# Kernel optimization log

Measured on AMD Instinct MI355X. Metric: run time of the kernel, lower is better.

## Reference

```python
import math
import jax, jax.numpy as jnp
from jax import lax

D_MODEL = 1024
BATCH = 8
SEQ = 4096
DEPTH = 4
DEC_BATCH = 8
DEC_SEQ = 64
PAST_LEN = 4096

CHUNK = 64
N_HEADS = 16
N_KV_HEADS = 2
HEAD_DIM = 64
GQA_GROUP = N_HEADS // N_KV_HEADS
QKV_DIM = (N_HEADS + 2 * N_KV_HEADS) * HEAD_DIM
WINDOW = 128
WIN_CHUNKS = WINDOW // CHUNK
ROPE_THETA = 10000.0
SSM_GROUP = 16
SSM_GROUPS = D_MODEL // SSM_GROUP
SSM_STATE = 64
D_FF = -(-8 * D_MODEL // (3 * 256)) * 256
N_ATTN_LAYERS = (DEPTH + 1) // 2
N_SSM_LAYERS = DEPTH // 2
DN_ALPHA = (2.0 * DEPTH) ** 0.25
DN_BETA = (8.0 * DEPTH) ** -0.25
LN_EPS = 1e-5
NEG_INF = -1e30


def layer_norm(x, g, b):
    xf = x.astype(jnp.float32)
    mu = xf.mean(-1, keepdims=True)
    var = jnp.square(xf - mu).mean(-1, keepdims=True)
    y = (xf - mu) * lax.rsqrt(var + LN_EPS) * g.astype(jnp.float32) + b.astype(jnp.float32)
    return y.astype(x.dtype)


def rope(x, pos):
    half = HEAD_DIM // 2
    inv = ROPE_THETA ** (-jnp.arange(half, dtype=jnp.float32) / half)
    ang = pos.astype(jnp.float32)[:, None] * inv[None, :]
    cos = jnp.cos(ang)[None, :, None, :]
    sin = jnp.sin(ang)[None, :, None, :]
    xf = x.astype(jnp.float32)
    x1, x2 = xf[..., :half], xf[..., half:]
    return jnp.concatenate([x1 * cos - x2 * sin, x2 * cos + x1 * sin], axis=-1).astype(x.dtype)


def sink_softmax(s, sink):
    m = jnp.maximum(s.max(-1, keepdims=True), sink)
    e = jnp.exp(s - m)
    return e / (e.sum(-1, keepdims=True) + jnp.exp(sink - m))


def qkv_proj(x, w_qkv, b_qkv, pos):
    B, T, _ = x.shape
    qkv = x @ w_qkv + b_qkv
    nq = N_HEADS * HEAD_DIM
    nk = N_KV_HEADS * HEAD_DIM
    q = rope(qkv[..., :nq].reshape(B, T, N_HEADS, HEAD_DIM), pos)
    k = rope(qkv[..., nq:nq + nk].reshape(B, T, N_KV_HEADS, HEAD_DIM), pos)
    v = qkv[..., nq + nk:].reshape(B, T, N_KV_HEADS, HEAD_DIM)
    return q.reshape(B, T, N_KV_HEADS, GQA_GROUP, HEAD_DIM), k, v


def attn_prompt(x, w_qkv, b_qkv, sinks, w_o, b_o):
    B, S, _ = x.shape
    NC = S // CHUNK
    q, k, v = qkv_proj(x, w_qkv, b_qkv, jnp.arange(S))
    pad = ((0, 0), (WIN_CHUNKS * CHUNK, 0), (0, 0), (0, 0))
    kc = jnp.pad(k, pad).reshape(B, NC + WIN_CHUNKS, CHUNK, N_KV_HEADS, HEAD_DIM)
    vc = jnp.pad(v, pad).reshape(B, NC + WIN_CHUNKS, CHUNK, N_KV_HEADS, HEAD_DIM)
    kb = jnp.concatenate([kc[:, j:j + NC] for j in range(WIN_CHUNKS + 1)], axis=2)
    vb = jnp.concatenate([vc[:, j:j + NC] for j in range(WIN_CHUNKS + 1)], axis=2)
    key_pos = (jnp.arange(NC)[:, None] - WIN_CHUNKS) * CHUNK + jnp.arange((WIN_CHUNKS + 1) * CHUNK)[None, :]
    qb = q.reshape(B, NC, CHUNK, N_KV_HEADS, GQA_GROUP, HEAD_DIM)
    s = jnp.einsum('bnqkgd,bnpkd->bnkgqp', qb, kb).astype(jnp.float32) * (HEAD_DIM ** -0.5)
    s = jnp.where((key_pos >= 0)[None, :, None, None, None, :], s, NEG_INF)
    p = sink_softmax(s, sinks.astype(jnp.float32).reshape(1, 1, N_KV_HEADS, GQA_GROUP, 1, 1))
    o = jnp.einsum('bnkgqp,bnpkd->bnqkgd', p.astype(vb.dtype), vb).reshape(B, S, N_HEADS * HEAD_DIM)
    y = o @ w_o + b_o
    return y, k[:, S - WINDOW:], v[:, S - WINDOW:]


def attn_sample(x, ck, cv, w_qkv, b_qkv, sinks, w_o, b_o):
    B, T, _ = x.shape
    R = ck.shape[1]
    q, k, v = qkv_proj(x, w_qkv, b_qkv, PAST_LEN + jnp.arange(T))
    kk = jnp.concatenate([ck.astype(k.dtype), k], axis=1)
    vv = jnp.concatenate([cv.astype(v.dtype), v], axis=1)
    s = jnp.einsum('btkgd,bpkd->bkgtp', q, kk).astype(jnp.float32) * (HEAD_DIM ** -0.5)
    p = sink_softmax(s, sinks.astype(jnp.float32).reshape(1, N_KV_HEADS, GQA_GROUP, 1, 1))
    o = jnp.einsum('bkgtp,bpkd->btkgd', p.astype(vv.dtype), vv).reshape(B, T, N_HEADS * HEAD_DIM)
    y = o @ w_o + b_o
    return y, kk[:, -R:], vv[:, -R:]


def s5_discretize(log_dt, a_re, a_im, b_re, b_im, c_re, c_im):
    dt = jnp.exp(log_dt.astype(jnp.float32))[:, None]
    a = lax.complex(a_re.astype(jnp.float32), a_im.astype(jnp.float32))
    a_bar = jnp.exp(dt * a)
    bmat = lax.complex(b_re.astype(jnp.float32), b_im.astype(jnp.float32))
    b_bar = ((a_bar - 1.0) / a)[..., None] * bmat
    c = lax.complex(c_re.astype(jnp.float32), c_im.astype(jnp.float32))
    return a_bar, b_bar, c


def _lin_combine(e1, e2):
    a1, b1 = e1
    a2, b2 = e2
    return a1 * a2, a2 * b1 + b2


def s5_block_scan(u, s0, a_bar, b_bar, c):
    bu = jnp.einsum('gpc,blgc->blgp', b_bar, u.astype(jnp.complex64))
    bu = bu.at[:, 0].add(a_bar * s0)
    a = jnp.broadcast_to(a_bar, bu.shape)
    _, s = lax.associative_scan(_lin_combine, (a, bu), axis=1)
    y = jnp.einsum('gcp,blgp->blgc', c, s).real
    return y, s[:, -1]


def s5_glu(x, u, y, d, w_glu, b_glu):
    B, T, _ = x.shape
    y = y.reshape(B, T, D_MODEL) + d.astype(jnp.float32) * u
    z = jax.nn.gelu(y)
    gv = z @ w_glu.astype(jnp.float32) + b_glu.astype(jnp.float32)
    return (gv[..., :D_MODEL] * jax.nn.sigmoid(gv[..., D_MODEL:])).astype(x.dtype)


def ssm_prompt(x, w_in, b_in, log_dt, a_re, a_im, b_re, b_im, c_re, c_im, d, w_glu, b_glu):
    B, S, _ = x.shape
    NC = S // CHUNK
    a_bar, b_bar, c = s5_discretize(log_dt, a_re, a_im, b_re, b_im, c_re, c_im)
    u = (x @ w_in + b_in).astype(jnp.float32)
    uc = u.reshape(B, NC, CHUNK, SSM_GROUPS, SSM_GROUP).transpose(1, 0, 2, 3, 4)
    s0 = jnp.zeros((B, SSM_GROUPS, SSM_STATE), jnp.complex64)

    def step(s, u_chunk):
        y_chunk, s_new = s5_block_scan(u_chunk, s, a_bar, b_bar, c)
        return s_new, y_chunk

    s_last, ys = lax.scan(step, s0, uc)
    y = ys.transpose(1, 0, 2, 3, 4)
    return s5_glu(x, u, y, d, w_glu, b_glu), s_last.real, s_last.imag


def ssm_sample(x, st_re, st_im, w_in, b_in, log_dt, a_re, a_im, b_re, b_im, c_re, c_im, d, w_glu, b_glu):
    B, T, _ = x.shape
    a_bar, b_bar, c = s5_discretize(log_dt, a_re, a_im, b_re, b_im, c_re, c_im)
    u = (x @ w_in + b_in).astype(jnp.float32)
    s0 = lax.complex(st_re.astype(jnp.float32), st_im.astype(jnp.float32))
    y, s_last = s5_block_scan(u.reshape(B, T, SSM_GROUPS, SSM_GROUP), s0, a_bar, b_bar, c)
    return s5_glu(x, u, y, d, w_glu, b_glu), s_last.real, s_last.imag


def swiglu(x, w_up, w_down):
    h = x @ w_up
    return (jax.nn.silu(h[..., :D_FF]) * h[..., D_FF:]) @ w_down


def setup_inputs(seed: int = 0) -> dict:
    key = jax.random.key(seed)
    ks = jax.random.split(key, 32)
    f32 = jnp.float32

    def nrm(k, shape, scale):
        return jax.random.normal(k, shape, f32) * scale

    cache_rows = min(WINDOW, PAST_LEN)
    n_idx = jnp.arange(SSM_STATE, dtype=f32)
    return {
        "x_prompt": nrm(ks[0], (BATCH, SEQ, D_MODEL), 1.0),
        "x_sample": nrm(ks[1], (DEC_BATCH, DEC_SEQ, D_MODEL), 1.0),
        "cache_k": nrm(ks[2], (N_ATTN_LAYERS, DEC_BATCH, cache_rows, N_KV_HEADS, HEAD_DIM), 1.0),
        "cache_v": nrm(ks[3], (N_ATTN_LAYERS, DEC_BATCH, cache_rows, N_KV_HEADS, HEAD_DIM), 1.0),
        "state_ssm_re": nrm(ks[4], (N_SSM_LAYERS, DEC_BATCH, SSM_GROUPS, SSM_STATE), 0.1),
        "state_ssm_im": nrm(ks[5], (N_SSM_LAYERS, DEC_BATCH, SSM_GROUPS, SSM_STATE), 0.1),
        "attn_w_qkv": nrm(ks[6], (N_ATTN_LAYERS, D_MODEL, QKV_DIM), D_MODEL ** -0.5),
        "attn_b_qkv": nrm(ks[7], (N_ATTN_LAYERS, QKV_DIM), 0.02),
        "attn_sinks": nrm(ks[8], (N_ATTN_LAYERS, N_HEADS), 0.5),
        "attn_w_o": nrm(ks[9], (N_ATTN_LAYERS, N_HEADS * HEAD_DIM, D_MODEL), (N_HEADS * HEAD_DIM) ** -0.5 * DN_BETA),
        "attn_b_o": nrm(ks[10], (N_ATTN_LAYERS, D_MODEL), 0.02),
        "ssm_w_in": nrm(ks[11], (N_SSM_LAYERS, D_MODEL, D_MODEL), D_MODEL ** -0.5),
        "ssm_b_in": nrm(ks[12], (N_SSM_LAYERS, D_MODEL), 0.02),
        "ssm_log_dt": jax.random.uniform(ks[13], (N_SSM_LAYERS, SSM_GROUPS), f32, math.log(1e-3), math.log(1e-1)),
        "ssm_a_re": -0.5 + nrm(ks[14], (N_SSM_LAYERS, SSM_GROUPS, SSM_STATE), 0.01),
        "ssm_a_im": jnp.pi * n_idx + nrm(ks[15], (N_SSM_LAYERS, SSM_GROUPS, SSM_STATE), 0.01),
        "ssm_b_re": nrm(ks[16], (N_SSM_LAYERS, SSM_GROUPS, SSM_STATE, SSM_GROUP), (2.0 * SSM_GROUP) ** -0.5),
        "ssm_b_im": nrm(ks[17], (N_SSM_LAYERS, SSM_GROUPS, SSM_STATE, SSM_GROUP), (2.0 * SSM_GROUP) ** -0.5),
        "ssm_c_re": nrm(ks[18], (N_SSM_LAYERS, SSM_GROUPS, SSM_GROUP, SSM_STATE), 0.5),
        "ssm_c_im": nrm(ks[19], (N_SSM_LAYERS, SSM_GROUPS, SSM_GROUP, SSM_STATE), 0.5),
        "ssm_d": nrm(ks[20], (N_SSM_LAYERS, D_MODEL), 1.0),
        "ssm_w_glu": jnp.concatenate([
            nrm(ks[21], (N_SSM_LAYERS, D_MODEL, D_MODEL), D_MODEL ** -0.5 * DN_BETA),
            nrm(ks[22], (N_SSM_LAYERS, D_MODEL, D_MODEL), D_MODEL ** -0.5)], axis=-1),
        "ssm_b_glu": nrm(ks[23], (N_SSM_LAYERS, 2 * D_MODEL), 0.02),
        "ffn_w_up": nrm(ks[24], (DEPTH, D_MODEL, 2 * D_FF), D_MODEL ** -0.5),
        "ffn_w_down": nrm(ks[25], (DEPTH, D_FF, D_MODEL), D_FF ** -0.5 * DN_BETA),
        "ln_gain": 1.0 + nrm(ks[26], (DEPTH, 2, D_MODEL), 0.02),
        "ln_bias": nrm(ks[27], (DEPTH, 2, D_MODEL), 0.02),
    }


def reference(x_prompt, x_sample, cache_k, cache_v, state_ssm_re, state_ssm_im,
              attn_w_qkv, attn_b_qkv, attn_sinks, attn_w_o, attn_b_o,
              ssm_w_in, ssm_b_in, ssm_log_dt, ssm_a_re, ssm_a_im, ssm_b_re, ssm_b_im,
              ssm_c_re, ssm_c_im, ssm_d, ssm_w_glu, ssm_b_glu,
              ffn_w_up, ffn_w_down, ln_gain, ln_bias):
    xp, xs = x_prompt, x_sample
    pk, pv, pre, pim = [], [], [], []
    sk, sv, sre, sim = [], [], [], []
    for i in range(DEPTH):
        l = i // 2
        if i % 2 == 0:
            mp, k_p, v_p = attn_prompt(xp, attn_w_qkv[l], attn_b_qkv[l], attn_sinks[l], attn_w_o[l], attn_b_o[l])
            ms, k_s, v_s = attn_sample(xs, cache_k[l], cache_v[l], attn_w_qkv[l], attn_b_qkv[l],
                                       attn_sinks[l], attn_w_o[l], attn_b_o[l])
            pk.append(k_p); pv.append(v_p); sk.append(k_s); sv.append(v_s)
# ... rest of the reference not shown
```

## Files before the change

kernel.hip:

```cpp
#include <hip/hip_runtime.h>
#include <hip/hip_cooperative_groups.h>
#include <cstdio>
#include <cstdint>
namespace cg = cooperative_groups;

#define LAS __attribute__((address_space(3)))
typedef unsigned short bf16_t;
typedef short bf16x8 __attribute__((ext_vector_type(8)));
typedef float f32x4 __attribute__((ext_vector_type(4)));
typedef float f32x2 __attribute__((ext_vector_type(2)));
typedef unsigned u32x4 __attribute__((ext_vector_type(4)));
typedef unsigned u32x2 __attribute__((ext_vector_type(2)));

constexpr int D = 1024, MP = 32768, MS = 512, MT = MP + MS, NQKV = 1280, DFF = 2816, NUP = 2 * DFF;
constexpr int NBC = 520;
constexpr int KT = 1152;
constexpr float ALPHA = 1.6817928305074290f;
constexpr float LN_EPS = 1e-5f;

enum { I_XP = 0, I_XS, I_CK, I_CV, I_SRE, I_SIM, I_WQKV, I_BQKV, I_SINK, I_WO, I_BO, I_WIN, I_BIN, I_LOGDT, I_ARE, I_AIM, I_BRE, I_BIM, I_CRE, I_CIM,
       I_SD, I_WGLU, I_BGLU, I_WUP, I_WDN, I_LNG, I_LNB, N_IN };

constexpr size_t O_YS = 33554432, O_KP = 34078720, O_VP = 34340864, O_REP = 34603008, O_IMP = 34668544, O_KSM = 34734080, O_VSM = 34996224,
                 O_RES = 35258368, O_IMS = 35323904;
// ... 471 lines not shown
};

__device__ __forceinline__ float wave_sum(float v) {
#pragma unroll
    for (int o = 1; o < 64; o <<= 1) v += __shfl_xor(v, o);
    return v;
}
__device__ __forceinline__ int perm_col(int n, int mode, int N) {
    if (mode == 1) { if (n >= 1152) return n; const int h = n >> 6, i = n & 63; return (h << 6) + (i < 32 ? 2 * i : 2 * (i - 32) + 1); }
    if (mode == 2) { const int half = N >> 1; return n < half ? 2 * n : 2 * (n - half) + 1; }
    if (mode == 3) {
        const int half = N >> 1, which = n < half ? 0 : 1, h = n - which * half;
        const int pn = h >> 7, r = h & 127, wc = r >> 5, fq = (r >> 3) & 3, bj = (r >> 2) & 1, jj = r & 3;
        return 256 * pn + 128 * bj + 32 * wc + 8 * fq + 2 * jj + which;
    }
    return n;
}
__device__ __forceinline__ void transpose_item(const float* W, int K, int N, bf16_t* WT, int mode, LAS float* scr, int item, int lane) {
    const int nblk = N / 32, kb = item / nblk, nb = item % nblk, k0 = 64 * kb, n0 = 32 * nb;
    float tmp[32];
#pragma unroll
    for (int i = 0; i < 32; ++i) tmp[i] = __builtin_nontemporal_load(W + (size_t)(k0 + 2 * i + (lane >> 5)) * N + n0 + (lane & 31));
#pragma unroll
    for (int i = 0; i < 32; ++i) scr[(2 * i + (lane >> 5)) * 33 + (lane & 31)] = tmp[i];
    asm volatile("s_waitcnt lgkmcnt(0)" ::: "memory");
    const int c = lane & 7;
#pragma unroll
    for (int j = 0; j < 4; ++j) { const int n = (lane >> 3) + 8 * j; const LAS float* s = scr + (8 * c) * 33 + n;
        u32x4 o; o.x = cvt_pk_bf16(s[0 * 33], s[1 * 33]); o.y = cvt_pk_bf16(s[2 * 33], s[3 * 33]); o.z = cvt_pk_bf16(s[4 * 33], s[5 * 33]); o.w = cvt_pk_bf16(s[6 * 33], s[7 * 33]);
        *(u32x4*)(WT + (size_t)perm_col(n0 + n, mode, N) * K + k0 + 8 * c) = o; }
    asm volatile("s_waitcnt lgkmcnt(0)" ::: "memory");
}
struct TItem { const float* W; bf16_t* WT; int K, N, mode, item; };
__device__ __forceinline__ void transpose_load(const TItem& t, int lane, float (&tmp)[32]) {
    const int nblk = t.N / 32, kb = t.item / nblk, nb = t.item % nblk, k0 = 64 * kb, n0 = 32 * nb;
#pragma unroll
    for (int i = 0; i < 32; ++i) tmp[i] = __builtin_nontemporal_load(t.W + (size_t)(k0 + 2 * i + (lane >> 5)) * t.N + n0 + (lane & 31));
}
__device__ __forceinline__ void transpose_finish(const TItem& t, LAS float* scr, int lane, const float (&tmp)[32]) {
    const int nblk = t.N / 32, kb = t.item / nblk, nb = t.item % nblk, k0 = 64 * kb, n0 = 32 * nb;
#pragma unroll
    for (int i = 0; i < 32; ++i) scr[(2 * i + (lane >> 5)) * 33 + (lane & 31)] = tmp[i];
    asm volatile("s_waitcnt lgkmcnt(0)" ::: "memory");
    const int c = lane & 7;
#pragma unroll
    for (int j = 0; j < 4; ++j) { const int n = (lane >> 3) + 8 * j; const LAS float* sp = scr + (8 * c) * 33 + n;
        u32x4 o; o.x = cvt_pk_bf16(sp[0 * 33], sp[1 * 33]); o.y = cvt_pk_bf16(sp[2 * 33], sp[3 * 33]); o.z = cvt_pk_bf16(sp[4 * 33], sp[5 * 33]); o.w = cvt_pk_bf16(sp[6 * 33], sp[7 * 33]);
        *(u32x4*)(t.WT + (size_t)perm_col(n0 + n, t.mode, t.N) * t.K + k0 + 8 * c) = o; }
    asm volatile("s_waitcnt lgkmcnt(0)" ::: "memory");
}
__device__ __forceinline__ void cis_red(double ang, float& c, float& s) {
    const double k = rint(ang * 0.15915494309189535); const float r = (float)(ang - k * 6.283185307179586);
    c = cosf(r); s = sinf(r);
}

struct Args { const float* in[N_IN]; float* out; unsigned char* ws; int ph_lo, ph_hi; };

__device__ __forceinline__ void prologue(const Args& a, LAS unsigned char* lds, int G, int bid, int wave_s) {
    int tid = wave_s * 64 + my_lane(); asm volatile("" : "+v"(tid));
    const int lane = tid & 63, wave = tid >> 6;
    const int gw = bid * 8 + wave, NGW = G * 8;
    unsigned char* ws = a.ws;
    LAS float* scr = (LAS float*)(lds + wave * 16384);
    constexpr int C_QKV = 16 * 40, C_WO = 16 * 32, C_GLU = 16 * 64, C_UP = 16 * 176, C_DN = 44 * 32;
    constexpr int NITEMS = 2 * C_QKV + 4 * C_WO + 2 * C_GLU + 4 * C_UP + 4 * C_DN;
#define TITEM_DECODE(T_, idx_) do { int r = (idx_); \
        if (r < 2 * C_QKV) { const int l = r / C_QKV; T_ = TItem{a.in[I_WQKV] + (size_t)l * D * NQKV, (bf16_t*)(ws + WS_WQKV) + (size_t)l * NQKV * D, D, NQKV, 1, r % C_QKV}; break; } r -= 2 * C_QKV; \
        if (r < 2 * C_WO) { const int l = r / C_WO; T_ = TItem{a.in[I_WO] + (size_t)l * D * D, (bf16_t*)(ws + WS_WO) + (size_t)l * D * D, D, D, 0, r % C_WO}; break; } r -= 2 * C_WO; \
        if (r < 2 * C_WO) { const int l = r / C_WO; T_ = TItem{a.in[I_WIN] + (size_t)l * D * D, (bf16_t*)(ws + WS_WIN) + (size_t)l * D * D, D, D, 0, r % C_WO}; break; } r -= 2 * C_WO; \
        if (r < 2 * C_GLU) { const int l = r / C_GLU; T_ = TItem{a.in[I_WGLU] + (size_t)l * D * 2 * D, (bf16_t*)(ws + WS_WGLU) + (size_t)l * 2 * D * D, D, 2 * D, 3, r % C_GLU}; break; } r -= 2 * C_GLU; \
        if (r < 4 * C_UP) { const int l = r / C_UP; T_ = TItem{a.in[I_WUP] + (size_t)l * D * NUP, (bf16_t*)(ws + WS_WUP) + (size_t)l * NUP * D, D, NUP, 3, r % C_UP}; break; } r -= 4 * C_UP; \
        { const int l = r / C_DN; T_ = TItem{a.in[I_WDN] + (size_t)l * DFF * D, (bf16_t*)(ws + WS_WDN) + (size_t)l * D * DFF, DFF, D, 0, r % C_DN}; } } while (0)
    for (int it = gw; it < NITEMS; it += 2 * NGW) {
        const bool has2 = it + NGW < NITEMS;
        TItem ta, tb; TITEM_DECODE(ta, it); TITEM_DECODE(tb, has2 ? it + NGW : it);
        float tma[32], tmb[32];
        transpose_load(ta, lane, tma);
        if (has2) transpose_load(tb, lane, tmb);
        transpose_finish(ta, scr, lane, tma);
        if (has2) transpose_finish(tb, scr, lane, tmb);
    }
#undef TITEM_DECODE
    bf16_t* XN = (bf16_t*)(ws + WS_XN);
    for (int row0 = gw; row0 < MT; row0 += 4 * NGW) {
        f32x4 v[4][4];
#pragma unroll
        for (int h = 0; h < 4; ++h) {
            const int row = row0 + h * NGW; const int rr = row < MT ? row : row0;
            const float* xr = rr < MP ? a.in[I_XP] + (size_t)rr * D : a.in[I_XS] + (size_t)(rr - MP) * D;
#pragma unroll
            for (int j = 0; j < 4; ++j) v[h][j] = __builtin_nontemporal_load((const f32x4*)xr + lane + 64 * j);
        }
#pragma unroll
        for (int h = 0; h < 4; ++h) {
            const int row = row0 + h * NGW;
            if (row < MT) {
#pragma unroll
                for (int j = 0; j < 4; ++j) { u32x2 w; w.x = cvt_pk_bf16(v[h][j][0], v[h][j][1]); w.y = cvt_pk_bf16(v[h][j][2], v[h][j][3]); *((u32x2*)(XN + (size_t)row * D) + lane + 64 * j) = w; }
            }
        }
    }
    const int gt = bid * 512 + tid, NGT = G * 512;
    for (int e = gt; e < 64; e += NGT) __hip_atomic_store((unsigned*)(ws + WS_CNT) + e, 0u, __ATOMIC_RELAXED, __HIP_MEMORY_SCOPE_AGENT);
    for (int e = gt; e < MT * 8; e += NGT) __hip_atomic_store((unsigned long long*)(ws + WS_XBUF) + e, 0ull, __ATOMIC_RELAXED, __HIP_MEMORY_SCOPE_AGENT);
    float* rope = (float*)(ws + WS_ROPE);
    for (int e = gt; e < 4160 * 32; e += NGT) { const int pos = e >> 5, i = e & 31; const double inv = exp(-(double)i * (9.210340371976184 / 32.0)); float c, s; cis_red((double)pos * inv, c, s); rope[2 * e] = c; rope[2 * e + 1] = s; }
    float* lamP = (float*)(ws + WS_LAMP); float* Bb = (float*)(ws + WS_BB);
    for (int e = gt; e < 2 * 64 * 64 * 65; e += NGT) {
        const int tau = e % 65, gp = e / 65, lg = gp >> 6;
        const double dt = exp((double)a.in[I_LOGDT][lg]); const double ar = a.in[I_ARE][gp], ai = a.in[I_AIM][gp];
        const float mag = (float)exp(dt * ar * tau); float c, s; cis_red(dt * ai * tau, c, s);
        lamP[2 * (size_t)e] = mag * c; lamP[2 * (size_t)e + 1] = mag * s;
    }
    for (int e = gt; e < 2 * 64 * 64 * 16; e += NGT) {
        const int gp = e >> 4, lg = gp >> 6;
        const double dt = exp((double)a.in[I_LOGDT][lg]); const double ar = a.in[I_ARE][gp], ai = a.in[I_AIM][gp];
        const double mag = exp(dt * ar); float c, s; cis_red(dt * ai, c, s);
        const double nr = mag * c - 1.0, ni = mag * s, den = ar * ar + ai * ai;
        const double fr_ = (nr * ar + ni * ai) / den, fi_ = (ni * ar - nr * ai) / den;
        const double br = a.in[I_BRE][e], bi = a.in[I_BIM][e];
        Bb[2 * (size_t)e] = (float)(fr_ * br - fi_ * bi); Bb[2 * (size_t)e + 1] = (float)(fr_ * bi + fi_ * br);
    }
    for (int e = gt; e < 2 * 8 * 128 * 128; e += NGT) {
        const int c = e & 127, r = (e >> 7) & 127, lb = e >> 14;
        const float kv = a.in[I_CK][e], vv = a.in[I_CV][e];
        const int i = c & 63, kc = (c & 64) + (i < 32 ? 2 * i : 2 * (i - 32) + 1);
        ((bf16_t*)(ws + WS_KS))[((size_t)lb * 192 + r) * 128 + kc] = (bf16_t)(cvt_pk_bf16(kv, 0.f) & 0xffffu);
        ((bf16_t*)(ws + WS_VS))[((size_t)lb * 192 + r) * 128 + c] = (bf16_t)(cvt_pk_bf16(vv, 0.f) & 0xffffu);
        if (r >= 64) { a.out[O_KSM + ((size_t)lb * 128 + (r - 64)) * 128 + c] = kv; a.out[O_VSM + ((size_t)lb * 128 + (r - 64)) * 128 + c] = vv; }
    }
}

__device__ __forceinline__ void ln_phase(float* X, bf16_t* XN, const float* gain, const float* bias, int G, int bid, int wave_s) {
    int tid = wave_s * 64 + my_lane(); asm volatile("" : "+v"(tid));
    const int lane = tid & 63, wave = tid >> 6, gw = bid * 8 + wave, NGW = G * 8;
    f32x4 gg[4], bb[4];
#pragma unroll
    for (int j = 0; j < 4; ++j) { gg[j] = *((const f32x4*)gain + lane + 64 * j); bb[j] = *((const f32x4*)bias + lane + 64 * j); }
    for (int row = gw; row < MT; row += NGW) {
        f32x4* xr = (f32x4*)(X + (size_t)row * D) + lane;
        f32x4 v[4]; float s = 0.f;
#pragma unroll
        for (int j = 0; j < 4; ++j) { v[j] = xr[64 * j]; s += (v[j][0] + v[j][1]) + (v[j][2] + v[j][3]); }
        const float mean = wave_sum(s) * (1.f / D); float s2 = 0.f;
#pragma unroll
        for (int j = 0; j < 4; ++j) { v[j] = v[j] - mean; s2 += (v[j][0] * v[j][0] + v[j][1] * v[j][1]) + (v[j][2] * v[j][2] + v[j][3] * v[j][3]); }
        const float rstd = 1.f / sqrtf(wave_sum(s2) * (1.f / D) + LN_EPS);
        u32x2* o8 = (u32x2*)(XN + (size_t)row * D) + lane;
#pragma unroll
        for (int j = 0; j < 4; ++j) { const f32x4 y = v[j] * rstd * gg[j] + bb[j]; xr[64 * j] = y; u32x2 w; w.x = cvt_pk_bf16(y[0], y[1]); w.y = cvt_pk_bf16(y[2], y[3]); o8[64 * j] = w; }
    }
}

__device__ __forceinline__ void attn_phase(LAS unsigned char* lds, const bf16_t* Q, const bf16_t* Kb, const bf16_t* Vb, const bf16_t* KS, const bf16_t* VS, bf16_t* O, const float* sinks, int G, int bid, int wave_s) {
    LAS bf16_t* Kl = (LAS bf16_t*)lds;
    LAS bf16_t* Vt = (LAS bf16_t*)(lds + 27648);
    int tid = wave_s * 64 + my_lane(); asm volatile("" : "+v"(tid));
    const int lane = tid & 63, wid = tid >> 6, fr = lane & 15, fq = lane >> 4;
    for (int u = bid; u < 1040; u += G) {
        int qrow0, kt0; const bf16_t* kbase; const bf16_t* vbase; int kvh;
        if (u < 1024) { const int b = u >> 7, c = (u >> 1) & 63; kvh = u & 1; qrow0 = b * 4096 + c * 64; kt0 = c >= 2 ? 0 : 2 - c;
            const long r0 = (long)b * 4096 + (long)(c - 2) * 64; kbase = Kb + r0 * 128 + kvh * 64; vbase = Vb + r0 * 128 + kvh * 64; }
        else { const int b = (u - 1024) >> 1; kvh = u & 1; qrow0 = MP + b * 64; kt0 = 0; kbase = KS + (size_t)b * 192 * 128 + kvh * 64; vbase = VS + (size_t)b * 192 * 128 + kvh * 64; }
        const int head = kvh * 8 + wid;
        bf16x8 qfa[4][2];
#pragma unroll
        for (int qt = 0; qt < 4; ++qt) { const size_t qoff = (size_t)(qrow0 + 16 * qt + fr) * D + head * 64; qfa[qt][0] = *(const bf16x8*)(Q + qoff + 8 * fq); qfa[qt][1] = *(const bf16x8*)(Q + qoff + 32 + 8 * fq); }
        u32x4 kvr[3], vvr[3];
#pragma unroll
        for (int i = 0; i < 3; ++i) {
            const int id = tid + 512 * i, row = id >> 3, pc = id & 7; const bool valid = (row >> 6) >= kt0;
            kvr[i] = (u32x4){0u, 0u, 0u, 0u}; vvr[i] = (u32x4){0u, 0u, 0u, 0u};
            if (valid) { kvr[i] = *(const u32x4*)(kbase + (long)row * 128 + pc * 8); vvr[i] = *(const u32x4*)(vbase + (long)row * 128 + pc * 8); }
        }
        asm volatile("s_waitcnt lgkmcnt(0)" ::: "memory"); __builtin_amdgcn_s_barrier(); asm volatile("" ::: "memory");
#pragma unroll
        for (int i = 0; i < 3; ++i) {
            const int id = tid + 512 * i, row = id >> 3, pc = id & 7;
            const u32x4 vv = vvr[i];
            *(LAS u32x4*)(Kl + row * 72 + pc * 8) = kvr[i];
            LAS bf16_t* vd = Vt + (pc * 8) * 200 + row;
            vd[0 * 200] = (bf16_t)(vv.x & 0xffffu); vd[1 * 200] = (bf16_t)(vv.x >> 16); vd[2 * 200] = (bf16_t)(vv.y & 0xffffu); vd[3 * 200] = (bf16_t)(vv.y >> 16);
            vd[4 * 200] = (bf16_t)(vv.z & 0xffffu); vd[5 * 200] = (bf16_t)(vv.z >> 16); vd[6 * 200] = (bf16_t)(vv.w & 0xffffu); vd[7 * 200] = (bf16_t)(vv.w >> 16);
        }
        asm volatile("s_waitcnt lgkmcnt(0)" ::: "memory"); __builtin_amdgcn_s_barrier(); asm volatile("" ::: "memory");
        const float sink = sinks[head] * 1.4426950408889634f;
#pragma unroll
        for (int qt = 0; qt < 4; ++qt) {
            const size_t qoff = (size_t)(qrow0 + 16 * qt + fr) * D + head * 64;
            bf16x8 qf[2];
            qf[0] = qfa[qt][0]; qf[1] = qfa[qt][1];
            f32x4 S[12];
#pragma unroll
            for (int kt = 0; kt < 12; ++kt) {
                S[kt] = (f32x4){0.f, 0.f, 0.f, 0.f};
#pragma unroll
                for (int ks = 0; ks < 2; ++ks) { const bf16x8 kf = *(const LAS bf16x8*)(Kl + (16 * kt + fr) * 72 + 32 * ks + 8 * fq); S[kt] = __builtin_amdgcn_mfma_f32_16x16x32_bf16(kf, qf[ks], S[kt], 0, 0, 0); }
            }
            if (kt0 > 0) {
#pragma unroll
                for (int kt = 0; kt < 8; ++kt) if (kt < 4 * kt0) S[kt] = (f32x4){-1e30f, -1e30f, -1e30f, -1e30f};
            }
            float mx = sink;
#pragma unroll
            for (int kt = 0; kt < 12; ++kt) mx = fmaxf(fmaxf(fmaxf(mx, S[kt][0]), fmaxf(S[kt][1], S[kt][2])), S[kt][3]);
            mx = fmaxf(mx, __shfl_xor(mx, 16)); mx = fmaxf(mx, __shfl_xor(mx, 32));
            float sum = 0.f;
#pragma unroll
            for (int kt = 0; kt < 12; ++kt) {
#pragma unroll
                for (int i = 0; i < 4; ++i) { const float p = __builtin_amdgcn_exp2f(S[kt][i] - mx); S[kt][i] = p; sum += p; }
            }
            sum += __shfl_xor(sum, 16); sum += __shfl_xor(sum, 32);
            sum += __builtin_amdgcn_exp2f(sink - mx);
            const float inv = 1.f / sum;
            f32x4 Oa[4];
#pragma unroll
            for (int dt = 0; dt < 4; ++dt) Oa[dt] = (f32x4){0.f, 0.f, 0.f, 0.f};
#pragma unroll
            for (int kb = 0; kb < 6; ++kb) {
                u32x4 pw; pw.x = cvt_pk_bf16(S[2 * kb][0], S[2 * kb][1]); pw.y = cvt_pk_bf16(S[2 * kb][2], S[2 * kb][3]);
                pw.z = cvt_pk_bf16(S[2 * kb + 1][0], S[2 * kb + 1][1]); pw.w = cvt_pk_bf16(S[2 * kb + 1][2], S[2 * kb + 1][3]);
                const bf16x8 pf = __builtin_bit_cast(bf16x8, pw);
#pragma unroll
                for (int dt = 0; dt < 4; ++dt) {
                    const LAS bf16_t* vp = Vt + (16 * dt + fr) * 200 + 32 * kb + 4 * fq;
                    const u32x2 lo = *(const LAS u32x2*)vp, hi = *(const LAS u32x2*)(vp + 16);
                    const u32x4 vw = (u32x4){lo.x, lo.y, hi.x, hi.y};
                    Oa[dt] = __builtin_amdgcn_mfma_f32_16x16x32_bf16(__builtin_bit_cast(bf16x8, vw), pf, Oa[dt], 0, 0, 0);
                }
            }
#pragma unroll
            for (int dt = 0; dt < 4; ++dt) { const f32x4 o = Oa[dt] * inv; u32x2 w; w.x = cvt_pk_bf16(o[0], o[1]); w.y = cvt_pk_bf16(o[2], o[3]); *(u32x2*)(O + qoff + 16 * dt + 4 * fq) = w; }
        }
    }
}

__device__ __forceinline__ void ssm_ktab(LAS unsigned char* lds, const float* cre, const float* cim, const float* lamP, const float* Bb, float* Ktab, int G, int bid, int wave_s) {
    int tid = wave_s * 64 + my_lane(); asm volatile("" : "+v"(tid));
    LAS f32x2* Cl = (LAS f32x2*)lds;
    LAS f32x2* Bl = (LAS f32x2*)(lds + 8192);
    LAS f32x2* Ll = (LAS f32x2*)(lds + 16384);
    for (int it = bid; it < 256; it += G) {
        const int g = it >> 2, t0 = (it & 3) * 16;
        __syncthreads();
        for (int e = tid; e < 1024; e += 512) {
            Cl[e] = (f32x2){cre[g * 1024 + e], cim[g * 1024 + e]};
            Bl[e] = *(const f32x2*)(Bb + ((size_t)g * 1024 + e) * 2);
            const int p = e >> 4, tt = e & 15; Ll[e] = *(const f32x2*)(lamP + ((size_t)(g * 64 + p) * 65 + t0 + tt) * 2);
        }
        __syncthreads();
        const int c = (tid >> 4) & 15, cp = tid & 15, th = tid >> 8;
        float acc[8];
#pragma unroll
        for (int r = 0; r < 8; ++r) acc[r] = 0.f;
#pragma unroll 4
        for (int p = 0; p < 64; ++p) {
            const f32x2 cc = Cl[c * 64 + p], bb = Bl[p * 16 + cp];
            const float uu = cc.x * bb.x - cc.y * bb.y, vv = cc.y * bb.x + cc.x * bb.y;
#pragma unroll
            for (int r = 0; r < 8; ++r) { const f32x2 lm = Ll[p * 16 + r * 2 + th]; acc[r] += lm.x * uu - lm.y * vv; }
        }
#pragma unroll
        for (int r = 0; r < 8; ++r) Ktab[((size_t)(g * 64 + t0 + r * 2 + th) * 16 + c) * 16 + cp] = acc[r];
    }
    __syncthreads();
}
__device__ __forceinline__ void ssm_w1t(const float* lamP, const float* Bb, bf16_t* W1t, int G, int bid, int wave_s) {
// ... 181 lines not shown
        const float* cre = a.in[I_CRE] + (size_t)l * 65536; const float* cim = a.in[I_CIM] + (size_t)l * 65536; \
        (void)U; (void)ZG; (void)DS; (void)T; (void)W1t; (void)Ktab; (void)lamP; (void)Bb; (void)cre; (void)cim;

    { int layer = 0;
    PH_BEGIN
#ifndef SKIP_PRO
        prologue(a, lds, G, bid, wave_s);
#endif
    PH_END }

#define DEFERRED_DOWN() do { const int pl = layer - 1; \
        pg8::Gemm gd{Hb, (const bf16_t*)(ws + WS_WDN) + (size_t)pl * D * DFF, DFF, DFF, DFF, 0, 0}; pg8::OneUnit Sd{128 + ((bid - 248) >> 2), (bid - 248) & 3}; \
        EpiResidLN<false> Ed{nullptr, X, XN, LnX{(unsigned long long*)(ws + WS_XBUF), (unsigned)(pl * 2 + 2), a.in[I_LNG] + (size_t)(pl * 2 + 1) * D, a.in[I_LNB] + (size_t)(pl * 2 + 1) * D, lds + 131072}}; \
        pg8::gemm_phase(lds, gd, Sd, Ed, wave_s); \
        asm volatile("s_waitcnt vmcnt(0)" ::: "memory"); __syncthreads(); \
        if (wave_s == 0) { __builtin_amdgcn_fence(__ATOMIC_RELEASE, "agent"); asm volatile("s_waitcnt vmcnt(0)" ::: "memory"); \
                           if (my_lane() == 0) __hip_atomic_fetch_add((unsigned*)(ws + WS_CNT) + layer, 1u, __ATOMIC_RELAXED, __HIP_MEMORY_SCOPE_AGENT); } } while (0)
#define WAIT_DEFERRED_DOWN() do { if (wave_s == 0) { unsigned sp_ = 0; \
            while ((unsigned)__builtin_amdgcn_readfirstlane(__hip_atomic_load((unsigned*)(ws + WS_CNT) + layer, __ATOMIC_RELAXED, __HIP_MEMORY_SCOPE_AGENT)) < 8u) { __builtin_amdgcn_s_sleep(2); if (++sp_ > (1u << 20)) break; } \
            __builtin_amdgcn_fence(__ATOMIC_ACQUIRE, "agent"); } \
        asm volatile("s_waitcnt vmcnt(0) lgkmcnt(0)" ::: "memory"); __syncthreads(); } while (0)
    for (int layer = 0; layer < 4; ++layer) {
        if ((layer & 1) == 0) {
            PH_BEGIN { ATT_PTRS
                const int defer = (G == 256 && layer > 0) ? 1 : 0;
                if (defer && bid >= 248) { DEFERRED_DOWN(); }
                else {
                pg8::Gemm g{XN, (const bf16_t*)(ws + WS_WQKV) + (size_t)l * NQKV * D, D, D, D, 0, 0}; pg8::StaticOrder S; S.init(defer ? MP : MT, NQKV, defer ? 248 : G, bid);
                EpiQKV E{a.in[I_BQKV] + l * NQKV, (const float*)(ws + WS_ROPE), Qb, Kb, Vb, KS, VS, OUT + O_KP + (size_t)l * 131072, OUT + O_VP + (size_t)l * 131072,
                         OUT + O_KSM + (size_t)l * 131072, OUT + O_VSM + (size_t)l * 131072};
#ifndef SKIP_QKV
                pg8::gemm_phase(lds, g, S, E, wave_s);
                if (defer && bid >= 144 && bid < 154) {
                    WAIT_DEFERRED_DOWN();
                    pg8::OneUnit S2{128 + (bid - 144) / 5, (bid - 144) % 5};
                    pg8::gemm_phase(lds, g, S2, E, wave_s);
                }
#endif
                }
            } PH_END
            PH_BEGIN { ATT_PTRS
#ifndef SKIP_ATT
                attn_phase(lds, Qb, Kb, Vb, KS, VS, Ob, a.in[I_SINK] + l * 16, G, bid, wave_s);
#endif
            } PH_END
            PH_BEGIN { ATT_PTRS
                pg8::Gemm g{Ob, (const bf16_t*)(ws + WS_WO) + (size_t)l * D * D, D, D, D, 0, 0}; pg8::PanelOrder S; S.init(MT, D, G, bid);
                EpiResidLN<false> E{a.in[I_BO] + l * D, X, XN,
                             LnX{(unsigned long long*)(ws + WS_XBUF), (unsigned)(layer * 2 + 1), a.in[I_LNG] + (size_t)(layer * 2) * D, a.in[I_LNB] + (size_t)(layer * 2) * D, lds + 131072}};
#ifndef SKIP_WO
                pg8::gemm_phase(lds, g, S, E, wave_s);
#endif
            } PH_END
        } else {
            PH_BEGIN { SSM_PTRS
                const int defer = (G == 256) ? 1 : 0;
                if (defer && bid >= 248) { DEFERRED_DOWN(); }
                else {
                pg8::Gemm g{XN, (const bf16_t*)(ws + WS_WIN) + (size_t)l * D * D, D, D, D, 0, 0}; pg8::StaticOrder S; S.init(defer ? MP : MT, D, defer ? 248 : G, bid);
                EpiSsmIn E{a.in[I_BIN] + l * D, U};
#ifndef SKIP_IN
                pg8::gemm_phase(lds, g, S, E, wave_s);
                if (defer && bid >= 16 && bid < 24) {
                    WAIT_DEFERRED_DOWN();
                    pg8::OneUnit S2{128 + ((bid - 16) >> 2), (bid - 16) & 3};
                    pg8::gemm_phase(lds, g, S2, E, wave_s);
                }
#endif
                }
                ssm_ktab(lds, cre, cim, lamP, Bb, Ktab, G, bid, wave_s);
                ssm_w1t(lamP, Bb, W1t, G, bid, wave_s);
            } PH_END
            PH_BEGIN { SSM_PTRS
                pg8::Gemm g{U + 128, W1t, 1024, KT, 1024, (size_t)NBC * KT, (size_t)128 * 1024}; pg8::GroupOrder S; S.init(3, 1, 64, G, bid, 0);
                EpiDS E{DS};
#ifndef SKIP_DS
                pg8::gemm_phase(lds, g, S, E, wave_s);
#endif
                if (G == 256) {
                    const int vc = (bid & 7) * 32 + (bid >> 3);
                    if (vc < 192) ssm_scan_local(DS, lamP, U, a.in[I_SRE] + (size_t)l * 32768, a.in[I_SIM] + (size_t)l * 32768, OUT + O_REP + (size_t)l * 32768, OUT + O_IMP + (size_t)l * 32768,
                                                 OUT + O_RES + (size_t)l * 32768, OUT + O_IMS + (size_t)l * 32768, vc / 3, vc % 3, wave_s);
                }
                ssm_toep(cre, cim, lamP, Ktab, T, G == 256 ? 1 : 0, G, bid, wave_s);
            } PH_END
            if ((int)gridDim.x != 256) { PH_BEGIN { SSM_PTRS
                ssm_scan(DS, lamP, U, a.in[I_SRE] + (size_t)l * 32768, a.in[I_SIM] + (size_t)l * 32768, OUT + O_REP + (size_t)l * 32768, OUT + O_IMP + (size_t)l * 32768,
                         OUT + O_RES + (size_t)l * 32768, OUT + O_IMS + (size_t)l * 32768, G, bid, wave_s);
            } PH_END }
            PH_BEGIN { SSM_PTRS
                pg8::Gemm g{U, T, KT, KT, KT, (size_t)NBC * KT, (size_t)1024 * KT}; pg8::GroupOrder S; S.init(3, 4, 64, G, bid, G == 256 ? 1 : 0);
                EpiToep E{U, a.in[I_SD] + l * D, ZG};
#ifndef SKIP_TOEP
                pg8::gemm_phase(lds, g, S, E, wave_s);
#endif
            } PH_END
            PH_BEGIN { SSM_PTRS
                pg8::Gemm g{ZG, (const bf16_t*)(ws + WS_WGLU) + (size_t)l * 2 * D * D, D, D, D, 0, 0}; pg8::PanelOrder S; S.init(MT, 2 * D, G, bid);
                EpiGLULN E{a.in[I_BGLU] + l * 2 * D, XN,
                           LnX{(unsigned long long*)(ws + WS_XBUF), (unsigned)(layer * 2 + 1), a.in[I_LNG] + (size_t)(layer * 2) * D, a.in[I_LNB] + (size_t)(layer * 2) * D, lds + 131072}};
#ifndef SKIP_GLU
                pg8::gemm_phase(lds, g, S, E, wave_s);
#endif
            } PH_END
        }
        PH_BEGIN {
            const int defer3 = (G == 256 && layer == 3) ? 1 : 0;
            unsigned* upcnt = (unsigned*)(ws + WS_CNT) + 16;
            if (defer3 && bid >= 248) {
                if (wave_s == 0) { unsigned sp_ = 0;
                    while ((unsigned)__builtin_amdgcn_readfirstlane(__hip_atomic_load(upcnt, __ATOMIC_RELAXED, __HIP_MEMORY_SCOPE_AGENT)) < 44u) { __builtin_amdgcn_s_sleep(4); if (++sp_ > (1u << 20)) break; }
                    __builtin_amdgcn_fence(__ATOMIC_ACQUIRE, "agent"); }
                asm volatile("s_waitcnt vmcnt(0) lgkmcnt(0)" ::: "memory"); __syncthreads();
                pg8::Gemm gd{Hb, (const bf16_t*)(ws + WS_WDN) + (size_t)layer * D * DFF, DFF, DFF, DFF, 0, 0}; pg8::OneUnit Sd{128 + ((bid - 248) >> 2), (bid - 248) & 3};
                EpiResidLN<true> Ed{nullptr, X, XN, LnX{(unsigned long long*)(ws + WS_XBUF), (unsigned)(layer * 2 + 2), a.in[I_LNG] + (size_t)(layer * 2 + 1) * D, a.in[I_LNB] + (size_t)(layer * 2 + 1) * D, lds + 131072}};
#ifndef SKIP_DN
                pg8::gemm_phase(lds, gd, Sd, Ed, wave_s);
#endif
            } else {
            pg8::Gemm g{XN, (const bf16_t*)(ws + WS_WUP) + (size_t)layer * NUP * D, D, D, D, 0, 0};
            pg8::PrefixOrder S; S.base.init(defer3 ? MP : MT, NUP, defer3 ? 248 : G, bid); S.has = (defer3 && bid >= 88 && bid < 132) ? 1 : 0; S.pm = 128 + (bid - 88) / 22; S.pn = (bid - 88) % 22;
            EpiSwiGLU E{Hb, defer3 ? upcnt : nullptr};
#ifndef SKIP_UP
            pg8::gemm_phase(lds, g, S, E, wave_s);
#endif
            }
        } PH_END
        PH_BEGIN {
            pg8::Gemm g{Hb, (const bf16_t*)(ws + WS_WDN) + (size_t)layer * D * DFF, DFF, DFF, DFF, 0, 0}; pg8::PanelOrder S; S.init((G == 256) ? MP : MT, D, G, bid);
            const LnX LX = LnX{(unsigned long long*)(ws + WS_XBUF), (unsigned)(layer * 2 + 2), a.in[I_LNG] + (size_t)(layer * 2 + 1) * D, a.in[I_LNB] + (size_t)(layer * 2 + 1) * D, lds + 131072};
#ifndef SKIP_DN
            if (layer == 3) { EpiResidLN<true> E{nullptr, X, XN, LX}; pg8::gemm_phase(lds, g, S, E, wave_s); }
            else { EpiResidLN<false> E{nullptr, X, XN, LX}; pg8::gemm_phase(lds, g, S, E, wave_s); }
#endif
        } PH_END
    }
}

extern "C" void kernel_launch(void* const* d_in, const int* in_sizes, int n_in, void* d_out, int out_size, void* d_ws, size_t ws_size, hipStream_t stream) {
    static int grid = 0;
    if (grid == 0) {
        if (n_in != N_IN || ws_size < WS_END2) { fprintf(stderr, "kernel_launch: unexpected n_in %d / ws_size %zu\n", n_in, ws_size); grid = -1; return; }
        int dev = 0, cus = 0, per_cu = 0;
        hipGetDevice(&dev); hipDeviceGetAttribute(&cus, hipDeviceAttributeMultiprocessorCount, dev);
        if (hipFuncSetAttribute((const void*)mega_fwd, hipFuncAttributeMaxDynamicSharedMemorySize, LDS_BYTES) != hipSuccess) { fprintf(stderr, "kernel_launch: hipFuncSetAttribute failed\n"); grid = -1; return; }
        hipOccupancyMaxActiveBlocksPerMultiprocessor(&per_cu, (const void*)mega_fwd, 512, LDS_BYTES);
        (void)hipGetLastError();
        if (per_cu < 1) fprintf(stderr, "kernel_launch: occupancy query says %d blocks per CU\n", per_cu);
        grid = cus > 0 ? cus : 256;
    }
    if (grid < 0) return;
    Args a{};
    for (int i = 0; i < N_IN; ++i) a.in[i] = (const float*)d_in[i];
    a.out = (float*)d_out; a.ws = (unsigned char*)d_ws; a.ph_lo = 0; a.ph_hi = 1000;
    void* args[] = {&a};
    hipError_t e = hipLaunchCooperativeKernel((const void*)mega_fwd, dim3(grid), dim3(512), args, LDS_BYTES, stream);
    if (e != hipSuccess) fprintf(stderr, "cooperative launch failed: %s (grid %d)\n", hipGetErrorString(e), grid);
}
```

Measured before the change: 3.822 ms.

## Rebalance Toeplitz build across blocks, simplify attention KV staging and input cast

When the grid has 256 blocks, the Toeplitz table build is redistributed over a virtual grid of 320 so that blocks not running the local scan take two work units each, balancing against the scan-bearing blocks. The attention KV load now stores each loaded row straight into LDS under __syncthreads instead of prefetching all rows into registers first. This lowers register pressure but exposes load latency. The input fp32-to-bf16 cast loop processes two rows per iteration instead of four.

```diff
diff --git a/kernel.hip b/kernel.hip
--- a/kernel.hip
+++ b/kernel.hip
@@ -577,22 +577,18 @@
     }
 #undef TITEM_DECODE
     bf16_t* XN = (bf16_t*)(ws + WS_XN);
-    for (int row0 = gw; row0 < MT; row0 += 4 * NGW) {
-        f32x4 v[4][4];
-#pragma unroll
-        for (int h = 0; h < 4; ++h) {
-            const int row = row0 + h * NGW; const int rr = row < MT ? row : row0;
-            const float* xr = rr < MP ? a.in[I_XP] + (size_t)rr * D : a.in[I_XS] + (size_t)(rr - MP) * D;
-#pragma unroll
-            for (int j = 0; j < 4; ++j) v[h][j] = __builtin_nontemporal_load((const f32x4*)xr + lane + 64 * j);
-        }
-#pragma unroll
-        for (int h = 0; h < 4; ++h) {
-            const int row = row0 + h * NGW;
-            if (row < MT) {
-#pragma unroll
-                for (int j = 0; j < 4; ++j) { u32x2 w; w.x = cvt_pk_bf16(v[h][j][0], v[h][j][1]); w.y = cvt_pk_bf16(v[h][j][2], v[h][j][3]); *((u32x2*)(XN + (size_t)row * D) + lane + 64 * j) = w; }
-            }
+    for (int row = gw; row < MT; row += 2 * NGW) {
+        const int row2 = row + NGW; const bool has2 = row2 < MT;
+        const float* xr = row < MP ? a.in[I_XP] + (size_t)row * D : a.in[I_XS] + (size_t)(row - MP) * D;
+        const float* xr2 = !has2 ? xr : (row2 < MP ? a.in[I_XP] + (size_t)row2 * D : a.in[I_XS] + (size_t)(row2 - MP) * D);
+        f32x4 v[4], v2[4];
+#pragma unroll
+        for (int j = 0; j < 4; ++j) { v[j] = __builtin_nontemporal_load((const f32x4*)xr + lane + 64 * j); v2[j] = __builtin_nontemporal_load((const f32x4*)xr2 + lane + 64 * j); }
+#pragma unroll
+        for (int j = 0; j < 4; ++j) { u32x2 w; w.x = cvt_pk_bf16(v[j][0], v[j][1]); w.y = cvt_pk_bf16(v[j][2], v[j][3]); *((u32x2*)(XN + (size_t)row * D) + lane + 64 * j) = w; }
+        if (has2) {
+#pragma unroll
+            for (int j = 0; j < 4; ++j) { u32x2 w; w.x = cvt_pk_bf16(v2[j][0], v2[j][1]); w.y = cvt_pk_bf16(v2[j][2], v2[j][3]); *((u32x2*)(XN + (size_t)row2 * D) + lane + 64 * j) = w; }
         }
     }
     const int gt = bid * 512 + tid, NGT = G * 512;
@@ -661,24 +657,18 @@
         bf16x8 qfa[4][2];
 #pragma unroll
         for (int qt = 0; qt < 4; ++qt) { const size_t qoff = (size_t)(qrow0 + 16 * qt + fr) * D + head * 64; qfa[qt][0] = *(const bf16x8*)(Q + qoff + 8 * fq); qfa[qt][1] = *(const bf16x8*)(Q + qoff + 32 + 8 * fq); }
-        u32x4 kvr[3], vvr[3];
+        __syncthreads();
 #pragma unroll
         for (int i = 0; i < 3; ++i) {
             const int id = tid + 512 * i, row = id >> 3, pc = id & 7; const bool valid = (row >> 6) >= kt0;
-            kvr[i] = (u32x4){0u, 0u, 0u, 0u}; vvr[i] = (u32x4){0u, 0u, 0u, 0u};
-            if (valid) { kvr[i] = *(const u32x4*)(kbase + (long)row * 128 + pc * 8); vvr[i] = *(const u32x4*)(vbase + (long)row * 128 + pc * 8); }
-        }
-        asm volatile("s_waitcnt lgkmcnt(0)" ::: "memory"); __builtin_amdgcn_s_barrier(); asm volatile("" ::: "memory");
-#pragma unroll
-        for (int i = 0; i < 3; ++i) {
-            const int id = tid + 512 * i, row = id >> 3, pc = id & 7;
-            const u32x4 vv = vvr[i];
-            *(LAS u32x4*)(Kl + row * 72 + pc * 8) = kvr[i];
+            u32x4 kv = (u32x4){0u, 0u, 0u, 0u}, vv = (u32x4){0u, 0u, 0u, 0u};
+            if (valid) { kv = *(const u32x4*)(kbase + (long)row * 128 + pc * 8); vv = *(const u32x4*)(vbase + (long)row * 128 + pc * 8); }
+            *(LAS u32x4*)(Kl + row * 72 + pc * 8) = kv;
             LAS bf16_t* vd = Vt + (pc * 8) * 200 + row;
             vd[0 * 200] = (bf16_t)(vv.x & 0xffffu); vd[1 * 200] = (bf16_t)(vv.x >> 16); vd[2 * 200] = (bf16_t)(vv.y & 0xffffu); vd[3 * 200] = (bf16_t)(vv.y >> 16);
             vd[4 * 200] = (bf16_t)(vv.z & 0xffffu); vd[5 * 200] = (bf16_t)(vv.z >> 16); vd[6 * 200] = (bf16_t)(vv.w & 0xffffu); vd[7 * 200] = (bf16_t)(vv.w >> 16);
         }
-        asm volatile("s_waitcnt lgkmcnt(0)" ::: "memory"); __builtin_amdgcn_s_barrier(); asm volatile("" ::: "memory");
+        __syncthreads();
         const float sink = sinks[head] * 1.4426950408889634f;
 #pragma unroll
         for (int qt = 0; qt < 4; ++qt) {
@@ -1026,7 +1016,11 @@
                     if (vc < 192) ssm_scan_local(DS, lamP, U, a.in[I_SRE] + (size_t)l * 32768, a.in[I_SIM] + (size_t)l * 32768, OUT + O_REP + (size_t)l * 32768, OUT + O_IMP + (size_t)l * 32768,
                                                  OUT + O_RES + (size_t)l * 32768, OUT + O_IMS + (size_t)l * 32768, vc / 3, vc % 3, wave_s);
                 }
-                ssm_toep(cre, cim, lamP, Ktab, T, G == 256 ? 1 : 0, G, bid, wave_s);
+                if (G == 256) {
+                    const int vc = (bid & 7) * 32 + (bid >> 3);
+                    if (vc < 192) ssm_toep(cre, cim, lamP, Ktab, T, 1, 320, vc, wave_s);
+                    else { ssm_toep(cre, cim, lamP, Ktab, T, 1, 320, 192 + 2 * (vc - 192), wave_s); ssm_toep(cre, cim, lamP, Ktab, T, 1, 320, 193 + 2 * (vc - 192), wave_s); }
+                } else ssm_toep(cre, cim, lamP, Ktab, T, 0, G, bid, wave_s);
             } PH_END
             if ((int)gridDim.x != 256) { PH_BEGIN { SSM_PTRS
                 ssm_scan(DS, lamP, U, a.in[I_SRE] + (size_t)l * 32768, a.in[I_SIM] + (size_t)l * 32768, OUT + O_REP + (size_t)l * 32768, OUT + O_IMP + (size_t)l * 32768,
```

After: 3.793 ms. No clear change (-0.8%).
